# Performance work log

Hardware: AMD Instinct MI355X
Metric: run time of the kernel (lower is better)

## Reference

```python
"""Hybrid autoregressive decoder trunk (DEPTH identical layers).

Per layer:
  h = RMSNorm(x)
  one combined input projection of h, columns partitioned into
    [MLA q-latent | MLA kv-latent | MLA shared rope key | HGRN2 q | HGRN2 forget | HGRN2 input | HGRN2 output gate | gate_A | gate_B]
  branch A: multi-head latent attention (low-rank q and kv, decoupled rotary key), causal softmax attention
  branch B: HGRN2 gated linear recurrence with state expansion (chunkwise), grouped RMSNorm and swish output gate
  merged = sigmoid(gate_A) * P_A(A) + sigmoid(gate_B) * P_B(B);  x = x + W_o merged
  x = x + W_down( silu(g) * u ),  [g, u] = causal depthwise conv3( W_up RMSNorm(x) )
Final RMSNorm.

Inputs: x (BATCH, SEQ, D_MODEL) float32, positions (BATCH, SEQ) int32, per-layer weights stacked on a leading DEPTH axis.
Output: (BATCH, SEQ, D_MODEL).
"""
import jax, jax.numpy as jnp
from jax import lax
import numpy as np

D_MODEL = 2048
BATCH = 1
SEQ = 8192
DEPTH = 4

MLA_HEADS = D_MODEL // 128
Q_LORA = 512
KV_LORA = 512
NOPE_DIM = 128
ROPE_DIM = 64
V_DIM = 128
ROPE_THETA = 10000.0
Q_BLOCK = 128
MASK_VALUE = -1e30
HGRN_HEADS = D_MODEL // 128
HGRN_DK = 128
HGRN_DV = 128
HGRN_K = HGRN_HEADS * HGRN_DK
HGRN_V = HGRN_HEADS * HGRN_DV
CHUNK = 64
MIN_FORGET = 1e-30
D_FF = ((8 * D_MODEL // 3 + 255) // 256) * 256
CONV_WIDTH = 3
EPS = 1e-6
IN_SPLITS = (Q_LORA, KV_LORA, ROPE_DIM, HGRN_K, HGRN_K, HGRN_V, HGRN_V, D_MODEL, D_MODEL)
IN_WIDTH = sum(IN_SPLITS)


def rmsnorm(x, g):
    xf = x.astype(jnp.float32)
    y = xf * lax.rsqrt(jnp.mean(xf * xf, axis=-1, keepdims=True) + EPS)
    return (y * g.astype(jnp.float32)).astype(x.dtype)


def rope_tables(positions):
    inv_freq = ROPE_THETA ** (-jnp.arange(0, ROPE_DIM, 2, dtype=jnp.float32) / ROPE_DIM)
    ang = positions.astype(jnp.float32)[..., None] * inv_freq
    return jnp.cos(ang)[:, :, None, :], jnp.sin(ang)[:, :, None, :]


def apply_rope(x, cos, sin):
    xf = x.astype(jnp.float32)
    x1, x2 = jnp.split(xf, 2, axis=-1)
    return jnp.concatenate([x1 * cos - x2 * sin, x2 * cos + x1 * sin], axis=-1).astype(x.dtype)


def causal_block_attention(q, k, v):
    B, S, H, Dqk = q.shape
    nb = S // Q_BLOCK
    scale = Dqk ** -0.5
    qb = q.reshape(B, nb, Q_BLOCK, H, Dqk).transpose(1, 0, 2, 3, 4)
    key_pos = jnp.arange(S)

    def one_block(args):
        q_blk, blk = args
        s = jnp.einsum('bqhd,bkhd->bhqk', q_blk, k).astype(jnp.float32) * scale
        q_pos = blk * Q_BLOCK + jnp.arange(Q_BLOCK)
        s = jnp.where(key_pos[None, :] <= q_pos[:, None], s, MASK_VALUE)
        p = jax.nn.softmax(s, axis=-1).astype(v.dtype)
        return jnp.einsum('bhqk,bkhd->bqhd', p, v)

    out = lax.map(one_block, (qb, jnp.arange(nb)))
    return out.transpose(1, 0, 2, 3, 4).reshape(B, S, H, v.shape[-1])


def hgrn2_chunkwise(q, k, log_f, v):
    B, S, H, DK = q.shape
    DV = v.shape[-1]
    nc = S // CHUNK

    def to_chunks(t):
        return t.astype(jnp.float32).reshape(B, nc, CHUNK, H, t.shape[-1]).transpose(1, 0, 3, 2, 4)

    qc, kc, gc, vc = to_chunks(q), to_chunks(k), to_chunks(log_f), to_chunks(v)
    causal = jnp.tril(jnp.ones((CHUNK, CHUNK), dtype=bool))[:, :, None]

    def step(state, inp):
        q_, k_, g_, v_ = inp
        b = jnp.cumsum(g_, axis=-2)
        diff = b[..., :, None, :] - b[..., None, :, :]
        decay = jnp.where(causal, jnp.exp(jnp.where(causal, diff, 0.0)), 0.0)
        scores = jnp.einsum('bhtd,bhsd,bhtsd->bhts', q_, k_, decay)
        o_intra = jnp.einsum('bhts,bhsv->bhtv', scores, v_)
        o_inter = jnp.einsum('bhtd,bhdv->bhtv', q_ * jnp.exp(b), state)
        b_last = b[..., -1:, :]
        k_dec = k_ * jnp.exp(b_last - b)
        new_state = state * jnp.exp(b_last[..., 0, :])[..., None] + jnp.einsum('bhsd,bhsv->bhdv', k_dec, v_)
        return new_state, o_intra + o_inter

    state0 = jnp.zeros((B, H, DK, DV), jnp.float32)
    _, out = lax.scan(step, state0, (qc, kc, gc, vc))
    return out.transpose(1, 0, 3, 2, 4).reshape(B, S, H, DV)


def causal_dwconv(u, w, b):
    S = u.shape[1]
    up = jnp.pad(u, ((0, 0), (CONV_WIDTH - 1, 0), (0, 0)))
    y = b
    for j in range(CONV_WIDTH):
        y = y + w[j] * up[:, j:j + S, :]
    return y


def setup_inputs(seed: int = 0) -> dict:
    key = jax.random.key(seed)
    ks = jax.random.split(key, 24)
    f32 = jnp.float32

    def nrm(k, shape, scale):
        return jax.random.normal(k, shape, f32) * scale

    def gain(k, shape):
        return 1.0 + 0.02 * jax.random.normal(k, shape, f32)

    res_scale = (2.0 * DEPTH) ** -0.5
    x = jax.random.normal(ks[0], (BATCH, SEQ, D_MODEL), f32)
    offsets = jax.random.randint(ks[1], (BATCH, 1), 0, 4096, dtype=jnp.int32)
    positions = offsets + jnp.arange(SEQ, dtype=jnp.int32)[None, :]
    return {
        "x": x,
        "positions": positions,
        "attn_norm_g": gain(ks[2], (DEPTH, D_MODEL)),
        "w_in": nrm(ks[3], (DEPTH, D_MODEL, IN_WIDTH), D_MODEL ** -0.5),
        "q_norm_g": gain(ks[4], (DEPTH, Q_LORA)),
        "w_uq": nrm(ks[5], (DEPTH, Q_LORA, MLA_HEADS * (NOPE_DIM + ROPE_DIM)), Q_LORA ** -0.5),
        "kv_norm_g": gain(ks[6], (DEPTH, KV_LORA)),
        "w_ukv": nrm(ks[7], (DEPTH, KV_LORA, MLA_HEADS * (NOPE_DIM + V_DIM)), KV_LORA ** -0.5),
        "hgrn_lb_logits": nrm(ks[8], (DEPTH, HGRN_K), 0.5),
        "hgrn_out_norm_g": gain(ks[9], (DEPTH, HGRN_DV)),
        "w_branch_a": nrm(ks[10], (DEPTH, MLA_HEADS * V_DIM, D_MODEL), (MLA_HEADS * V_DIM) ** -0.5),
        "w_branch_b": nrm(ks[11], (DEPTH, HGRN_V, D_MODEL), HGRN_V ** -0.5),
        "w_out": nrm(ks[12], (DEPTH, D_MODEL, D_MODEL), D_MODEL ** -0.5 * res_scale),
        "ffn_norm_g": gain(ks[13], (DEPTH, D_MODEL)),
        "w_up": nrm(ks[14], (DEPTH, D_MODEL, 2 * D_FF), D_MODEL ** -0.5),
        "conv_w": nrm(ks[15], (DEPTH, CONV_WIDTH, 2 * D_FF), CONV_WIDTH ** -0.5),
        "conv_b": nrm(ks[16], (DEPTH, 2 * D_FF), 0.01),
        "w_down": nrm(ks[17], (DEPTH, D_FF, D_MODEL), D_FF ** -0.5 * res_scale),
        "final_norm_g": gain(ks[18], (D_MODEL,)),
    }


def reference(x, positions, attn_norm_g, w_in, q_norm_g, w_uq, kv_norm_g, w_ukv, hgrn_lb_logits,
              hgrn_out_norm_g, w_branch_a, w_branch_b, w_out, ffn_norm_g, w_up, conv_w, conv_b,
              w_down, final_norm_g):
    B, S, _ = x.shape
    cos, sin = rope_tables(positions)
    p = jax.nn.softmax(hgrn_lb_logits.astype(jnp.float32), axis=0)
    lower_bounds = jnp.cumsum(p, axis=0) - p[0]
    split_points = [int(s) for s in np.cumsum(IN_SPLITS)[:-1]]

    for l in range(DEPTH):
        h = rmsnorm(x, attn_norm_g[l])
        proj = h @ w_in[l]
        c_q, c_kv, k_rope, hq, hf, hi, hg, gate_a, gate_b = jnp.split(proj, split_points, axis=-1)

        q = (rmsnorm(c_q, q_norm_g[l]) @ w_uq[l]).reshape(B, S, MLA_HEADS, NOPE_DIM + ROPE_DIM)
        kv = (rmsnorm(c_kv, kv_norm_g[l]) @ w_ukv[l]).reshape(B, S, MLA_HEADS, NOPE_DIM + V_DIM)
        q_nope, q_pe = q[..., :NOPE_DIM], q[..., NOPE_DIM:]
        k_nope, v = kv[..., :NOPE_DIM], kv[..., NOPE_DIM:]
        q_pe = apply_rope(q_pe, cos, sin)
        k_pe = jnp.broadcast_to(apply_rope(k_rope[:, :, None, :], cos, sin), (B, S, MLA_HEADS, ROPE_DIM))
        attn = causal_block_attention(jnp.concatenate([q_nope, q_pe], axis=-1),
                                      jnp.concatenate([k_nope, k_pe], axis=-1), v)
        attn = attn.reshape(B, S, MLA_HEADS * V_DIM)

        lb = lower_bounds[l]
        z = hf.astype(jnp.float32)
        forget = lb + (1.0 - lb) * jax.nn.sigmoid(z)
        log_f = jnp.log(jnp.maximum(forget, MIN_FORGET))
        k_in = 1.0 - forget
        rec = hgrn2_chunkwise(jax.nn.silu(hq).reshape(B, S, HGRN_HEADS, HGRN_DK),
                              k_in.reshape(B, S, HGRN_HEADS, HGRN_DK),
                              log_f.reshape(B, S, HGRN_HEADS, HGRN_DK),
                              hi.reshape(B, S, HGRN_HEADS, HGRN_DV)).astype(x.dtype)
        rec = rmsnorm(rec, hgrn_out_norm_g[l]) * jax.nn.silu(hg.reshape(B, S, HGRN_HEADS, HGRN_DV))
        rec = rec.reshape(B, S, HGRN_V)

        merged = (jax.nn.sigmoid(gate_a) * (attn @ w_branch_a[l])
                  + jax.nn.sigmoid(gate_b) * (rec @ w_branch_b[l]))
        x = x + merged @ w_out[l]

        h = rmsnorm(x, ffn_norm_g[l])
        u = causal_dwconv(h @ w_up[l], conv_w[l], conv_b[l])
        g, up = jnp.split(u, 2, axis=-1)
        x = x + (jax.nn.silu(g) * up) @ w_down[l]

    return rmsnorm(x, final_norm_g)
```

## Files before the change

kernel.hip:

```cpp
#include <hip/hip_runtime.h>
#include <cstdio>
#include <cstdint>
namespace pg8 {
#define PG8_LAS __attribute__((address_space(3)))
typedef unsigned short bf16_t;
typedef short bf16x8 __attribute__((ext_vector_type(8)));
typedef float f32x4 __attribute__((ext_vector_type(4)));
typedef unsigned u32x4 __attribute__((ext_vector_type(4)));
constexpr int BM = 256, BK = 64, HALF = 128, HTB = HALF * BK * 2  , STAGE_BYTES = 8 * HTB, NXCD = 8, WGM = 8;

__host__ __device__ __forceinline__ int lds_byte(int r, int c) { const int st = (r >> 4) * 2 + (c >> 5), rr = r & 15, cc = c & 31, ob = rr * 64 + cc * 2; return st * 1024 + (ob ^ (((ob >> 9) & 1) << 5)); }
__host__ __device__ __forceinline__ void stage_rc(int b, int& R, int& C) { const int st = b / 1024, sb = b % 1024, swz = sb ^ (((sb >> 9) & 1) << 5); R = (st >> 1) * 16 + swz / 64; C = (st & 1) * 32 + (swz % 64) / 2; }
__host__ __device__ __forceinline__ int perm32(int rho) { const int n = rho >> 4, i = rho & 15; return 8 * (i >> 2) + 4 * n + (i & 3); }

struct Unit { int pm, pn; };
struct Gemm { const bf16_t* A; const bf16_t* Bt; int M, N, K, lda, ldb; };

struct StaticOrder {
    int nM, nN, nwg, G, c;
    __host__ __device__ void init(int M, int N, int G_, int c_) { nM = M / BM; nN = N / BM; nwg = nM * nN; G = G_; c = c_; }
    __host__ __device__ bool next(int i, Unit& u) const {
        const long L = (long)i * G + c; if (L >= nwg) return false;
        int wgid = (int)L; { const int q = nwg / NXCD, r = nwg % NXCD, xcd = wgid % NXCD, off = wgid / NXCD; wgid = (xcd < r ? xcd * (q + 1) : r * (q + 1) + (xcd - r) * q) + off; }
        const int nig = WGM * nN, gid = wgid / nig, fm = gid * WGM, gsz = (nM - fm) < WGM ? (nM - fm) : WGM;
// ... 443 lines not shown
}
template <int KIND> __device__ __forceinline__ void transpose_item(const float* W, int K, int Nsrc, bf16* WT, const float* scale, LAS float* scr, int kb, int nb, int lane) {
    const int k0 = 64 * kb, n0 = 32 * nb, sc = srcmap<KIND>(n0 + (lane & 31));
#pragma unroll 8
    for (int i = 0; i < 32; ++i) { const int kk = 2 * i + (lane >> 5); float v = 0.f;
        if (sc >= 0) { v = ((const GAS float*)W)[(size_t)(k0 + kk) * Nsrc + sc]; if (scale) v *= ((const GAS float*)scale)[k0 + kk]; }
        scr[kk * 33 + (lane & 31)] = v; }
    LDS_WAIT(); asm volatile("" ::: "memory");
    const int c = lane & 7;
#pragma unroll
    for (int j = 0; j < 4; ++j) { const int n = (lane >> 3) + 8 * j; const LAS float* s = scr + (8 * c) * 33 + n;
        v4u o; o.x = pk2(s[0 * 33], s[1 * 33]); o.y = pk2(s[2 * 33], s[3 * 33]); o.z = pk2(s[4 * 33], s[5 * 33]); o.w = pk2(s[6 * 33], s[7 * 33]);
        *(GAS v4u*)(WT + (size_t)(n0 + n) * K + k0 + 8 * c) = o; }
    LDS_WAIT(); asm volatile("" ::: "memory");
}
__device__ __forceinline__ void rms_row_to_bf16(const float* xrow, const float* gain, bf16* orow, float* xcopy, int lane) {
    const GAS f32x4* xr = (const GAS f32x4*)xrow + lane;
    f32x4 v[8]; float s = 0.f;
#pragma unroll
    for (int j = 0; j < 8; ++j) { v[j] = xr[64 * j]; s += (v[j].x * v[j].x + v[j].y * v[j].y) + (v[j].z * v[j].z + v[j].w * v[j].w); }
    const float rstd = 1.0f / sqrtf(wave_sum(s) * (1.f / DM) + EPS);
    if (xcopy) { GAS f32x4* xc = (GAS f32x4*)xcopy + lane;
#pragma unroll
        for (int j = 0; j < 8; ++j) xc[64 * j] = v[j]; }
    GAS v2u* o8 = (GAS v2u*)orow + lane;
#pragma unroll
    for (int j = 0; j < 8; ++j) { const f32x4 g = *((const GAS f32x4*)gain + lane + 64 * j);
        v2u w; w.x = pk2(v[j].x * rstd * g.x, v[j].y * rstd * g.y); w.y = pk2(v[j].z * rstd * g.z, v[j].w * rstd * g.w); o8[64 * j] = w; }
}
__device__ __forceinline__ void rms_row_f32(float* xrow, const float* gain, int lane) {
// ... 179 lines not shown
            for (int d0 = 0; d0 < 4; ++d0) qr[8 + d0] = *(const bf16x8*)(QR + (size_t)q * 1024 + h * 64 + d0 * 16 + hi * 8);
            f32x16 o[4];
#pragma unroll
            for (int e = 0; e < 4; ++e)
#pragma unroll
                for (int r = 0; r < 16; ++r) o[e][r] = 0.f;
            float m = -__builtin_inff(), l = 0.f;
            for (int t = 0; t < NT; ++t) {
                VM_WAIT(); __syncthreads();
                if (t + 1 < NT) FA_ISSUE(t + 1, (t + 1) & 1);
                {
                    const LAS unsigned char* sb = lds + (t & 1) * STG;
                    f32x16 p0, p1;
#pragma unroll
                    for (int r = 0; r < 16; ++r) { p0[r] = 0.f; p1[r] = 0.f; }
#pragma unroll
                    for (int d0 = 0; d0 < 12; ++d0) { const bf16x8 k0 = *(const LAS bf16x8*)(sb + kfo + d0 * 2048), k1 = *(const LAS bf16x8*)(sb + kfo + d0 * 2048 + 512);
                        p0 = __builtin_amdgcn_mfma_f32_32x32x16_bf16(k0, qr[d0], p0, 0, 0, 0); p1 = __builtin_amdgcn_mfma_f32_32x32x16_bf16(k1, qr[d0], p1, 0, 0, 0); }
                    if (64 * t + 63 > qw) {
                        const int kb = 64 * t + 8 * hi - q;
#pragma unroll
                        for (int r = 0; r < 16; ++r) { const int dk = kb + 16 * (r >> 3) + (r & 7); if (dk > 0) p0[r] = -__builtin_inff(); if (dk + 32 > 0) p1[r] = -__builtin_inff(); }
                    }
                    float mx = fmaxf(p0[0], p1[0]);
#pragma unroll
                    for (int r = 1; r < 16; ++r) mx = fmaxf(mx, fmaxf(p0[r], p1[r]));
                    mx = hmax(mx);
                    { const float mn = fmaxf(m, mx), alpha = __builtin_amdgcn_exp2f(m - mn); m = mn; l *= alpha;
#pragma unroll
                        for (int e = 0; e < 4; ++e)
#pragma unroll
                            for (int r = 0; r < 16; ++r) o[e][r] *= alpha; }
                    float ps = 0.f;
// ... 29 lines not shown
constexpr int L_TOT = 0, L_KT = 4096;
constexpr int L_QA = 4096, L_QB = 20480, L_KA0 = 28672, L_KA1 = 36864, L_SSP = 53248;
__device__ __forceinline__ float log2_(float x) { return __builtin_amdgcn_logf(x); }
__device__ __forceinline__ float exp2_(float x) { return __builtin_amdgcn_exp2f(x); }
__device__ __forceinline__ bf16x8 pk8(const f32x16& p, int b) {
    v4u w; w.x = pg8::cvt_pk_bf16(p[b], p[b + 1]); w.y = pg8::cvt_pk_bf16(p[b + 2], p[b + 3]); w.z = pg8::cvt_pk_bf16(p[b + 4], p[b + 5]); w.w = pg8::cvt_pk_bf16(p[b + 6], p[b + 7]);
    return __builtin_bit_cast(bf16x8, w);
}
#define HG_GATES(HFp, lbv, t0, h) \
    float kk[16], bl[16]; { float run_ = 0.f; const float* zp_ = (HFp) + (size_t)((t0) + 16 * tg) * 2048 + (h) * 128 + d; \
      _Pragma("unroll") for (int i = 0; i < 16; ++i) { const float z_ = zp_[(size_t)i * 2048]; const float f_ = (lbv) + (1.f - (lbv)) * sigm(z_); kk[i] = 1.f - f_; run_ += log2_(fmaxf(f_, 1e-30f)); bl[i] = run_; } }

__device__ __forceinline__ void pass1(unsigned char* ws, LAS unsigned char* lds, int layer, int vcu, int G) {
    int tid = threadIdx.x; asm volatile("" : "+v"(tid));
    const int lane = tid & 63, w = __builtin_amdgcn_readfirstlane(tid >> 6), d = tid & 127, tg = tid >> 7, r32 = lane & 31, hi = lane >> 5;
    const float* HF = (const float*)(ws + WS_HF); const bf16* VTH = (const bf16*)(ws + WS_VTH); float* HU = (float*)(ws + WS_HU); float* GAM = (float*)(ws + WS_RRAW);
    const float* LB = (const float*)(ws + WS_LB) + layer * 2048;
    LAS float* tot = (LAS float*)(lds + L_TOT); LAS unsigned char* KT = lds + L_KT;
    const int fsw = (d >> 1) & 7, fsr = (r32 >> 1) & 7, et = w >> 1, dt0 = 2 * (w & 1);
    for (int unit = vcu; unit < NH * 128; unit += G) {
        const int h = unit >> 7, c = unit & 127, t0 = c * 64;
        const float lb = LB[h * 128 + d];
        HG_GATES(HF, lb, t0, h);
        tot[tg * 128 + d] = bl[15];
        __syncthreads();
        float pre = 0.f, all = 0.f;
#pragma unroll
        for (int j = 0; j < 4; ++j) { const float v = tot[j * 128 + d]; pre += (j < tg) ? v : 0.f; all += v; }
        { float kh[16];
#pragma unroll
          for (int i = 0; i < 16; ++i) kh[i] = kk[i] * exp2_(all - (pre + bl[i]));
          v4u c0, c1; c0.x = pk2(kh[0], kh[1]); c0.y = pk2(kh[2], kh[3]); c0.z = pk2(kh[4], kh[5]); c0.w = pk2(kh[6], kh[7]);
          c1.x = pk2(kh[8], kh[9]); c1.y = pk2(kh[10], kh[11]); c1.z = pk2(kh[12], kh[13]); c1.w = pk2(kh[14], kh[15]);
          *(LAS v4u*)(KT + d * 128 + (((2 * tg) ^ fsw) << 4)) = c0; *(LAS v4u*)(KT + d * 128 + (((2 * tg + 1) ^ fsw) << 4)) = c1; }
        if (tg == 0) GAM[(size_t)(h * 128 + c) * 128 + d] = exp2_(all);
        bf16x8 af[4];
#pragma unroll
        for (int ks = 0; ks < 4; ++ks) af[ks] = *(const bf16x8*)(VTH + (size_t)(h * 128 + 32 * et + r32) * S_ + t0 + 16 * ks + 8 * hi);
        __syncthreads();
#pragma unroll
        for (int dd = 0; dd < 2; ++dd) { const int dt = dt0 + dd; f32x16 acc;
#pragma unroll
            for (int r = 0; r < 16; ++r) acc[r] = 0.f;
#pragma unroll
            for (int ks = 0; ks < 4; ++ks) { const bf16x8 bq = *(const LAS bf16x8*)(KT + (32 * dt + r32) * 128 + (((2 * ks + hi) ^ fsr) << 4)); acc = __builtin_amdgcn_mfma_f32_32x32x16_bf16(af[ks], bq, acc, 0, 0, 0); }
            float* up = HU + ((size_t)(h * 128 + c) * 128 + 32 * et + 4 * hi) * 128 + 32 * dt + r32;
#pragma unroll
            for (int r = 0; r < 16; ++r) up[(size_t)((r & 3) + 8 * (r >> 2)) * 128] = acc[r]; }
        __syncthreads();
    }
}
__device__ __forceinline__ void scan(unsigned char* ws, int gtid, int nthr) {
    const float* HU = (const float*)(ws + WS_HU); const float* GAM = (const float*)(ws + WS_RRAW); bf16* HS = (bf16*)(ws + WS_HS);
    for (int idx = gtid; idx < NH * 128 * 64; idx += nthr) {
        const int h = idx >> 13, e = (idx >> 6) & 127, d = 2 * (idx & 63);
        float s0 = 0.f, s1 = 0.f;
#pragma unroll 8
        for (int c = 0; c < 128; ++c) { const size_t base = ((size_t)(h * 128 + c) * 128 + e) * 128 + d;
            *(unsigned*)(HS + base) = pk2(s0, s1);
            const f32x2 u = *(const f32x2*)(HU + base), gm = *(const f32x2*)(GAM + (size_t)(h * 128 + c) * 128 + d);
            s0 = gm.x * s0 + u.x; s1 = gm.y * s1 + u.y; }
    }
}
__device__ __forceinline__ void pass3(unsigned char* ws, LAS unsigned char* lds, const float* gain, int layer, int vcu, int G) {
    int tid = threadIdx.x; asm volatile("" : "+v"(tid));
    const int lane = tid & 63, w = __builtin_amdgcn_readfirstlane(tid >> 6), d = tid & 127, tg = tid >> 7, r32 = lane & 31, hi = lane >> 5;
    const float* HF = (const float*)(ws + WS_HF); const bf16* HQ = (const bf16*)(ws + WS_HQ); const bf16* HG = (const bf16*)(ws + WS_HG); const bf16* VTH = (const bf16*)(ws + WS_VTH);
    const bf16* HS = (const bf16*)(ws + WS_HS); bf16* REC = (bf16*)(ws + WS_REC); const float* LB = (const float*)(ws + WS_LB) + layer * 2048;
    LAS float* tot = (LAS float*)(lds + L_TOT); LAS float* SSP = (LAS float*)(lds + L_SSP);
    const int et = w & 3, tb = w >> 2, pr = (r32 & 0x13) | ((r32 & 4) << 1) | ((r32 & 8) >> 1);
    const int eo = (d >> 3) * 16, ei = (d & 7) * 2;
    for (int unit = vcu; unit < NH * 128; unit += G) {
        const int h = unit >> 7, c = unit & 127, t0 = c * 64;
        const float lb = LB[h * 128 + d];
        HG_GATES(HF, lb, t0, h);
        float qv[16];
// ... 51 lines not shown
        ss += __shfl_xor(ss, 32);
        if (hi == 0) SSP[(tb * 4 + et) * 32 + r32] = ss;
        __syncthreads();
        const float rstd = 1.0f / sqrtf((SSP[(tb * 4 + 0) * 32 + r32] + SSP[(tb * 4 + 1) * 32 + r32] + SSP[(tb * 4 + 2) * 32 + r32] + SSP[(tb * 4 + 3) * 32 + r32]) * (1.f / 128.f) + EPS);
        { const size_t ro = (size_t)(t0 + 32 * tb + r32) * 2048 + h * 128 + 32 * et + 4 * hi;
#pragma unroll
          for (int g4 = 0; g4 < 4; ++g4) { const f32x4 gn = *(const GAS f32x4*)(gain + 32 * et + 4 * hi + 8 * g4); const v2u hv = *(const v2u*)(HG + ro + 8 * g4);
              v2u ov; ov.x = pk2(o[4 * g4] * rstd * gn.x * bflo(hv.x), o[4 * g4 + 1] * rstd * gn.y * bfhi(hv.x)); ov.y = pk2(o[4 * g4 + 2] * rstd * gn.z * bflo(hv.y), o[4 * g4 + 3] * rstd * gn.w * bfhi(hv.y));
              *(v2u*)(REC + ro + 8 * g4) = ov; } }
        __syncthreads();
    }
}
#undef HG_GATES
}

#ifndef NAIVE_ATTN
#define NAIVE_ATTN 0
#endif
#ifndef NAIVE_HGRN
#define NAIVE_HGRN 0
#endif
struct Args { const float* in[19]; float* out; unsigned char* ws; };
enum { I_X = 0, I_POS, I_ANG, I_WIN, I_QNG, I_WUQ, I_KVNG, I_WUKV, I_LBL, I_HONG, I_WA, I_WB, I_WO, I_FNG, I_WUP, I_CW, I_CB, I_WDN, I_FING };

__global__ void __launch_bounds__(NTHR, 2) mk_fwd(Args args) {
    extern __shared__ __attribute__((aligned(16))) unsigned char lds_raw[];
    LAS unsigned char* lds = (LAS unsigned char*)lds_raw;
    const int tid = threadIdx.x, lane = tid & 63, wave = __builtin_amdgcn_readfirstlane(tid >> 6);
    const int G = gridDim.x, bx = blockIdx.x, vcu = (G % 8 == 0) ? (bx % 8) * (G / 8) + bx / 8 : bx;
    const int gw = vcu * NWAVES + wave, ngw = G * NWAVES;
    unsigned char* ws = args.ws;
    for (int u = tid; u < (LDS_BYTES - LDSCTL_OFF) / 4; u += NTHR) ((LAS unsigned*)(lds + LDSCTL_OFF))[u] = 0u;
    __syncthreads();
    XcdBarrier bar = xcd_barrier_post((unsigned*)(ws + WS_CTL) + CW_BAR, (volatile LAS unsigned*)(lds + MISC_OFF) + 8);
    float* X = args.out;
    if (tid < 19) ((LAS unsigned long long*)(lds + MISC_OFF + 128))[tid] = ((const __attribute__((address_space(4))) unsigned long long*)__builtin_amdgcn_kernarg_segment_ptr())[tid];
    __syncthreads();
#define INP(i) ((const float*)(((unsigned long long)(unsigned)__builtin_amdgcn_readfirstlane((int)(((LAS const unsigned long long*)(lds + MISC_OFF + 128))[i] >> 32)) << 32) | (unsigned long long)(unsigned)__builtin_amdgcn_readfirstlane((int)(unsigned)((LAS const unsigned long long*)(lds + MISC_OFF + 128))[i])))

    {
        LAS float* scr = (LAS float*)(lds + RING_OFF + wave * 16384);
        constexpr int I_IN = 32 * (WINR / 32), I_UQ = 8 * 96, I_K = 8 * 64, I_V = 8 * 64, I_SQ = 32 * 64, I_UP = 32 * 352, I_DN = 88 * 64;
        constexpr int PER_LAYER = I_IN + I_UQ + I_K + I_V + 3 * I_SQ + I_UP + I_DN;
        for (int it = gw; it < DEPTH * PER_LAYER; it += ngw) {
            const int l = it / PER_LAYER; int r = it % PER_LAYER;
            unsigned char* wl = ws + WS_W + (size_t)l * LW;
            if (r < I_IN) { transpose_item<1>(INP(I_WIN) + (size_t)l * DM * INW, DM, INW, (bf16*)(wl + LW_IN), nullptr, scr, r / (WINR / 32), r % (WINR / 32), lane); continue; } r -= I_IN;
            if (r < I_UQ) { transpose_item<2>(INP(I_WUQ) + (size_t)l * QL * 3072, QL, 3072, (bf16*)(wl + LW_UQ), INP(I_QNG) + l * QL, scr, r / 96, r % 96, lane); continue; } r -= I_UQ;
            if (r < I_K) { transpose_item<3>(INP(I_WUKV) + (size_t)l * KVL * 4096, KVL, 4096, (bf16*)(wl + LW_K), INP(I_KVNG) + l * KVL, scr, r / 64, r % 64, lane); continue; } r -= I_K;
            if (r < I_V) { transpose_item<4>(INP(I_WUKV) + (size_t)l * KVL * 4096, KVL, 4096, (bf16*)(wl + LW_V), INP(I_KVNG) + l * KVL, scr, r / 64, r % 64, lane); continue; } r -= I_V;
            if (r < I_SQ) { transpose_item<0>(INP(I_WA) + (size_t)l * DM * DM, DM, DM, (bf16*)(wl + LW_A), nullptr, scr, r / 64, r % 64, lane); continue; } r -= I_SQ;
            if (r < I_SQ) { transpose_item<0>(INP(I_WB) + (size_t)l * DM * DM, DM, DM, (bf16*)(wl + LW_B), nullptr, scr, r / 64, r % 64, lane); continue; } r -= I_SQ;
            if (r < I_SQ) { transpose_item<0>(INP(I_WO) + (size_t)l * DM * DM, DM, DM, (bf16*)(wl + LW_O), nullptr, scr, r / 64, r % 64, lane); continue; } r -= I_SQ;
            if (r < I_UP) { transpose_item<5>(INP(I_WUP) + (size_t)l * DM * DFF2, DM, DFF2, (bf16*)(wl + LW_UP), nullptr, scr, r / 352, r % 352, lane); continue; } r -= I_UP;
            transpose_item<0>(INP(I_WDN) + (size_t)l * DFF * DM, DFF, DM, (bf16*)(wl + LW_DN), nullptr, scr, r / 64, r % 64, lane);
        }
        { const GAS int* pos = (const GAS int*)INP(I_POS); float* COS = (float*)(ws + WS_COS); float* SIN = (float*)(ws + WS_SIN);
          for (int i = vcu * NTHR + tid; i < S_ * 32; i += G * NTHR) { const float ang = (float)pos[i >> 5] * c_invf[i & 31]; float sn, cs; sincos_f64(ang, sn, cs); COS[i] = cs; SIN[i] = sn; } }
        { const GAS float* lg = (const GAS float*)INP(I_LBL); float* LB = (float*)(ws + WS_LB);
          for (int c = vcu * NTHR + tid; c < 2048; c += G * NTHR) { const float a0 = lg[c], a1 = lg[2048 + c], a2 = lg[4096 + c], a3 = lg[6144 + c];
              const float mx = fmaxf(fmaxf(a0, a1), fmaxf(a2, a3)); const float e0 = expf(a0 - mx), e1 = expf(a1 - mx), e2 = expf(a2 - mx), e3 = expf(a3 - mx); const float inv = 1.f / (e0 + e1 + e2 + e3);
              LB[c] = 0.f; LB[2048 + c] = e1 * inv; LB[4096 + c] = (e1 + e2) * inv; LB[6144 + c] = (e1 + e2 + e3) * inv; } }
        for (int m = gw; m < S_; m += ngw) rms_row_to_bf16(INP(I_X) + (size_t)m * DM, INP(I_ANG), (bf16*)(ws + WS_XN) + (size_t)m * DM, X + (size_t)m * DM, lane);
    }
    xcd_barrier(bar);

    for (int l = 0; l < DEPTH; ++l) {
        unsigned char* wl = ws + WS_W + (size_t)l * LW;
#define lane_l ({ int l_ = lane; asm volatile("" : "+v"(l_)); l_; })
        unsigned char* wsl = ws; int Gl = G, bxl = bx, gwl = gw, ngwl = ngw, vcul = vcu; float* Xl = X;
        asm volatile("" : "+s"(wsl), "+s"(Gl), "+s"(bxl), "+s"(gwl), "+s"(ngwl), "+s"(vcul), "+s"(Xl));
        { pg8::Gemm g{(const pg8::bf16_t*)(wsl + WS_XN), (const pg8::bf16_t*)(wl + LW_IN), S_, NNAT, DM, DM, DM}; pg8::StaticOrder S; S.init(S_, NNAT, Gl, bxl);
          pg8::EpiIn E{wsl}; pg8::gemm_phase<pg8::EpiIn, pg8::StaticOrder, true, true>(lds + RING_OFF, g, S, E); }
        { pg8::Gemm g{(const pg8::bf16_t*)(wl + LW_IN) + (size_t)NNAT * DM, (const pg8::bf16_t*)(wsl + WS_XN), 2048, S_, DM, DM, DM}; pg8::StaticOrder S; S.init(2048, S_, Gl, bxl);
          pg8::EpiStore E{(pg8::bf16_t*)(wsl + WS_VTH), S_}; pg8::gemm_phase<pg8::EpiStore, pg8::StaticOrder, true, true>(lds + RING_OFF, g, S, E); }
        xcd_barrier(bar);
        for (int m = gwl; m < S_; m += ngwl) latent_norm_row((bf16*)(wsl + WS_CQKV) + (size_t)m * 1024, lane_l);
        xcd_barrier(bar);
        { pg8::Gemm g{(const pg8::bf16_t*)(wsl + WS_CQKV), (const pg8::bf16_t*)(wl + LW_UQ), S_, 3072, QL, 1024, QL}; pg8::StaticOrder S; S.init(S_, 3072, Gl, bxl);
          pg8::EpiQ E{wsl}; pg8::gemm_phase<pg8::EpiQ, pg8::StaticOrder, true, true>(lds + RING_OFF, g, S, E); }
        { pg8::Gemm g{(const pg8::bf16_t*)(wsl + WS_CQKV) + 512, (const pg8::bf16_t*)(wl + LW_K), S_, 2048, KVL, 1024, KVL}; pg8::StaticOrder S; S.init(S_, 2048, Gl, bxl);
          pg8::EpiStore E{(pg8::bf16_t*)(wsl + WS_KN), 2048}; pg8::gemm_phase<pg8::EpiStore, pg8::StaticOrder, true, true>(lds + RING_OFF, g, S, E); }
        { pg8::Gemm g{(const pg8::bf16_t*)(wl + LW_V), (const pg8::bf16_t*)(wsl + WS_CQKV) + 512, 2048, S_, KVL, KVL, 1024}; pg8::StaticOrder S; S.init(2048, S_, Gl, bxl);
          pg8::EpiStore E{(pg8::bf16_t*)(wsl + WS_VT), S_}; pg8::gemm_phase<pg8::EpiStore, pg8::StaticOrder, true, true>(lds + RING_OFF, g, S, E); }
#if NAIVE_HGRN
        hgrn_naive(wsl, l, gwl, ngwl, lane_l);
        xcd_barrier(bar);
#else
        hg::pass1(wsl, lds + RING_OFF, l, vcul, Gl);
        xcd_barrier(bar);
        hg::scan(wsl, vcul * NTHR + (int)threadIdx.x, Gl * NTHR);
        xcd_barrier(bar);
#endif
#if NAIVE_ATTN
        attn_naive(wsl, (LAS float*)(lds + RING_OFF) + wave * 192, gwl, ngwl, lane_l);
#else
        fa::attn_fast(wsl, lds + RING_OFF, vcul, Gl);
#endif
#if NAIVE_HGRN
        hgrn_normgate(wsl, INP(I_HONG) + l * 128, gwl, ngwl, lane_l);
#else
        hg::pass3(wsl, lds + RING_OFF, INP(I_HONG) + l * 128, l, vcul, Gl);
#endif
        xcd_barrier(bar);
        { pg8::Gemm g{(const pg8::bf16_t*)(wsl + WS_ATT), (const pg8::bf16_t*)(wl + LW_A), S_, DM, DM, DM, DM}; pg8::StaticOrder S; S.init(S_, DM, Gl, bxl);
          pg8::EpiGateA E{wsl}; pg8::gemm_phase<pg8::EpiGateA, pg8::StaticOrder, true, true>(lds + RING_OFF, g, S, E); }
        { pg8::Gemm g{(const pg8::bf16_t*)(wsl + WS_REC), (const pg8::bf16_t*)(wl + LW_B), S_, DM, DM, DM, DM}; pg8::StaticOrder S; S.init(S_, DM, Gl, bxl);
          pg8::EpiGateB E{wsl}; pg8::gemm_phase<pg8::EpiGateB, pg8::StaticOrder, true, true>(lds + RING_OFF, g, S, E); }
        xcd_barrier(bar);
        { pg8::Gemm g{(const pg8::bf16_t*)(wsl + WS_MRG), (const pg8::bf16_t*)(wl + LW_O), S_, DM, DM, DM, DM}; pg8::StaticOrder S; S.init(S_, DM, Gl, bxl);
          pg8::EpiRes E{Xl}; pg8::gemm_phase<pg8::EpiRes, pg8::StaticOrder, true, true>(lds + RING_OFF, g, S, E); }
        xcd_barrier(bar);
        for (int m = gwl; m < S_; m += ngwl) rms_row_to_bf16(Xl + (size_t)m * DM, INP(I_FNG) + l * DM, (bf16*)(wsl + WS_XN) + (size_t)m * DM, nullptr, lane_l);
        xcd_barrier(bar);
        { pg8::Gemm g{(const pg8::bf16_t*)(wsl + WS_XN), (const pg8::bf16_t*)(wl + LW_UP), S_, DFF2, DM, DM, DM}; pg8::StaticOrder S; S.init(S_, DFF2, Gl, bxl);
          pg8::EpiStore E{(pg8::bf16_t*)(wsl + WS_U), DFF2}; pg8::gemm_phase<pg8::EpiStore, pg8::StaticOrder, true, true>(lds + RING_OFF, g, S, E); }
        xcd_barrier(bar);
        conv_gate(wsl, INP(I_CW) + (size_t)l * 3 * DFF2, INP(I_CB) + (size_t)l * DFF2, gwl, ngwl, lane_l);
        xcd_barrier(bar);
        { pg8::Gemm g{(const pg8::bf16_t*)(wsl + WS_ACT), (const pg8::bf16_t*)(wl + LW_DN), S_, DM, DFF, DFF, DFF}; pg8::StaticOrder S; S.init(S_, DM, Gl, bxl);
          pg8::EpiRes E{Xl}; pg8::gemm_phase<pg8::EpiRes, pg8::StaticOrder, true, true>(lds + RING_OFF, g, S, E); }
        xcd_barrier(bar);
        if (l + 1 < DEPTH) { for (int m = gwl; m < S_; m += ngwl) rms_row_to_bf16(Xl + (size_t)m * DM, INP(I_ANG) + (l + 1) * DM, (bf16*)(wsl + WS_XN) + (size_t)m * DM, nullptr, lane_l);
            xcd_barrier(bar); }
        else { for (int m = gwl; m < S_; m += ngwl) rms_row_f32(Xl + (size_t)m * DM, INP(I_FING), lane_l); }
    }
}

#undef lane_l
extern "C" void kernel_launch(void* const* d_in, const int* in_sizes, int n_in, void* d_out, int out_size, void* d_ws, size_t ws_size, hipStream_t stream) {
    static int grid = 0;
    if (grid == 0) {
        if (n_in != 19 || in_sizes[0] != S_ * DM || out_size != S_ * DM || ws_size < WS_END) { fprintf(stderr, "kernel_launch: shape/workspace mismatch (n_in %d, in0 %d, out %d, ws %zu need %zu)\n", n_in, n_in > 0 ? in_sizes[0] : -1, out_size, ws_size, (size_t)WS_END); grid = -1; return; }
        int dev = 0, cus = 0, per_cu = 0;
        if (hipGetDevice(&dev) != hipSuccess || hipDeviceGetAttribute(&cus, hipDeviceAttributeMultiprocessorCount, dev) != hipSuccess) { grid = -1; return; }
        if (hipFuncSetAttribute((const void*)mk_fwd, hipFuncAttributeMaxDynamicSharedMemorySize, LDS_BYTES) != hipSuccess) { fprintf(stderr, "kernel_launch: hipFuncSetAttribute failed\n"); grid = -1; return; }
        if (hipOccupancyMaxActiveBlocksPerMultiprocessor(&per_cu, (const void*)mk_fwd, NTHR, LDS_BYTES) != hipSuccess || per_cu < 1) { fprintf(stderr, "kernel_launch: occupancy query reports %d blocks per CU\n", per_cu); }
        (void)hipGetLastError();
        grid = cus;
// ... 9 lines not shown
```

Baseline: 8.890 ms.

## Pipeline weight transpose loads, software-pipeline attention K loads, store HGRN partials in bf16

The weight-transpose prologue is rewritten as a two-deep software pipeline: the next item's global loads are issued before the current item is processed through LDS. In the attention QK loop, LDS fragment loads are double-buffered and interleaved with MFMAs using sched_barrier fences. The HGRN chunk partial states (HU) are stored as bf16 instead of fp32, halving the scan's traffic at some precision cost. PROBE-controlled repetition macros are also added for timing experiments, but they default to one repetition.

```diff
diff --git a/kernel.hip b/kernel.hip
--- a/kernel.hip
+++ b/kernel.hip
@@ -481,6 +481,11 @@
         *(GAS v4u*)(WT + (size_t)(n0 + n) * K + k0 + 8 * c) = o; }
     LDS_WAIT(); asm volatile("" ::: "memory");
 }
+
+struct TItem { const float* src; const float* scale; bf16* dst; int K, Nsrc, k0, n0, sc; };
+__device__ __forceinline__ int srcmap_rt(int kind, int n) {
+    switch (kind) { case 1: return srcmap<1>(n); case 2: return srcmap<2>(n); case 3: return srcmap<3>(n); case 4: return srcmap<4>(n); case 5: return srcmap<5>(n); default: return n; }
+}
 __device__ __forceinline__ void rms_row_to_bf16(const float* xrow, const float* gain, bf16* orow, float* xcopy, int lane) {
     const GAS f32x4* xr = (const GAS f32x4*)xrow + lane;
     f32x4 v[8]; float s = 0.f;
@@ -690,9 +695,22 @@
                     f32x16 p0, p1;
 #pragma unroll
                     for (int r = 0; r < 16; ++r) { p0[r] = 0.f; p1[r] = 0.f; }
-#pragma unroll
-                    for (int d0 = 0; d0 < 12; ++d0) { const bf16x8 k0 = *(const LAS bf16x8*)(sb + kfo + d0 * 2048), k1 = *(const LAS bf16x8*)(sb + kfo + d0 * 2048 + 512);
-                        p0 = __builtin_amdgcn_mfma_f32_32x32x16_bf16(k0, qr[d0], p0, 0, 0, 0); p1 = __builtin_amdgcn_mfma_f32_32x32x16_bf16(k1, qr[d0], p1, 0, 0, 0); }
+                    {
+#define FA_KLD(g, A0, A1, B0, B1) do { A0 = *(const LAS bf16x8*)(sb + kfo + (2 * (g)) * 2048); A1 = *(const LAS bf16x8*)(sb + kfo + (2 * (g)) * 2048 + 512); \
+                                       B0 = *(const LAS bf16x8*)(sb + kfo + (2 * (g) + 1) * 2048); B1 = *(const LAS bf16x8*)(sb + kfo + (2 * (g) + 1) * 2048 + 512); } while (0)
+#define FA_KMM(g, A0, A1, B0, B1) do { p0 = __builtin_amdgcn_mfma_f32_32x32x16_bf16(A0, qr[2 * (g)], p0, 0, 0, 0); p1 = __builtin_amdgcn_mfma_f32_32x32x16_bf16(A1, qr[2 * (g)], p1, 0, 0, 0); \
+                                       p0 = __builtin_amdgcn_mfma_f32_32x32x16_bf16(B0, qr[2 * (g) + 1], p0, 0, 0, 0); p1 = __builtin_amdgcn_mfma_f32_32x32x16_bf16(B1, qr[2 * (g) + 1], p1, 0, 0, 0); } while (0)
+                        bf16x8 xa0, xa1, xb0, xb1, ya0, ya1, yb0, yb1;
+                        FA_KLD(0, xa0, xa1, xb0, xb1); __builtin_amdgcn_sched_barrier(0);
+                        FA_KLD(1, ya0, ya1, yb0, yb1); __builtin_amdgcn_sched_barrier(0); FA_KMM(0, xa0, xa1, xb0, xb1); __builtin_amdgcn_sched_barrier(0);
+                        FA_KLD(2, xa0, xa1, xb0, xb1); __builtin_amdgcn_sched_barrier(0); FA_KMM(1, ya0, ya1, yb0, yb1); __builtin_amdgcn_sched_barrier(0);
+                        FA_KLD(3, ya0, ya1, yb0, yb1); __builtin_amdgcn_sched_barrier(0); FA_KMM(2, xa0, xa1, xb0, xb1); __builtin_amdgcn_sched_barrier(0);
+                        FA_KLD(4, xa0, xa1, xb0, xb1); __builtin_amdgcn_sched_barrier(0); FA_KMM(3, ya0, ya1, yb0, yb1); __builtin_amdgcn_sched_barrier(0);
+                        FA_KLD(5, ya0, ya1, yb0, yb1); __builtin_amdgcn_sched_barrier(0); FA_KMM(4, xa0, xa1, xb0, xb1); __builtin_amdgcn_sched_barrier(0);
+                        FA_KMM(5, ya0, ya1, yb0, yb1);
+#undef FA_KLD
+#undef FA_KMM
+                    }
                     if (64 * t + 63 > qw) {
                         const int kb = 64 * t + 8 * hi - q;
 #pragma unroll
@@ -752,7 +770,7 @@
 __device__ __forceinline__ void pass1(unsigned char* ws, LAS unsigned char* lds, int layer, int vcu, int G) {
     int tid = threadIdx.x; asm volatile("" : "+v"(tid));
     const int lane = tid & 63, w = __builtin_amdgcn_readfirstlane(tid >> 6), d = tid & 127, tg = tid >> 7, r32 = lane & 31, hi = lane >> 5;
-    const float* HF = (const float*)(ws + WS_HF); const bf16* VTH = (const bf16*)(ws + WS_VTH); float* HU = (float*)(ws + WS_HU); float* GAM = (float*)(ws + WS_RRAW);
+    const float* HF = (const float*)(ws + WS_HF); const bf16* VTH = (const bf16*)(ws + WS_VTH); bf16* HU = (bf16*)(ws + WS_HU); float* GAM = (float*)(ws + WS_RRAW);
     const float* LB = (const float*)(ws + WS_LB) + layer * 2048;
     LAS float* tot = (LAS float*)(lds + L_TOT); LAS unsigned char* KT = lds + L_KT;
     const int fsw = (d >> 1) & 7, fsr = (r32 >> 1) & 7, et = w >> 1, dt0 = 2 * (w & 1);
@@ -782,22 +800,22 @@
             for (int r = 0; r < 16; ++r) acc[r] = 0.f;
 #pragma unroll
             for (int ks = 0; ks < 4; ++ks) { const bf16x8 bq = *(const LAS bf16x8*)(KT + (32 * dt + r32) * 128 + (((2 * ks + hi) ^ fsr) << 4)); acc = __builtin_amdgcn_mfma_f32_32x32x16_bf16(af[ks], bq, acc, 0, 0, 0); }
-            float* up = HU + ((size_t)(h * 128 + c) * 128 + 32 * et + 4 * hi) * 128 + 32 * dt + r32;
-#pragma unroll
-            for (int r = 0; r < 16; ++r) up[(size_t)((r & 3) + 8 * (r >> 2)) * 128] = acc[r]; }
+            bf16* up = HU + ((size_t)(h * 128 + c) * 128 + 32 * et + 4 * hi) * 128 + 32 * dt + r32;
+#pragma unroll
+            for (int r = 0; r < 16; ++r) up[(size_t)((r & 3) + 8 * (r >> 2)) * 128] = (bf16)f2bf(acc[r]); }
         __syncthreads();
     }
 }
 __device__ __forceinline__ void scan(unsigned char* ws, int gtid, int nthr) {
-    const float* HU = (const float*)(ws + WS_HU); const float* GAM = (const float*)(ws + WS_RRAW); bf16* HS = (bf16*)(ws + WS_HS);
+    const bf16* HU = (const bf16*)(ws + WS_HU); const float* GAM = (const float*)(ws + WS_RRAW); bf16* HS = (bf16*)(ws + WS_HS);
     for (int idx = gtid; idx < NH * 128 * 64; idx += nthr) {
         const int h = idx >> 13, e = (idx >> 6) & 127, d = 2 * (idx & 63);
         float s0 = 0.f, s1 = 0.f;
 #pragma unroll 8
         for (int c = 0; c < 128; ++c) { const size_t base = ((size_t)(h * 128 + c) * 128 + e) * 128 + d;
             *(unsigned*)(HS + base) = pk2(s0, s1);
-            const f32x2 u = *(const f32x2*)(HU + base), gm = *(const f32x2*)(GAM + (size_t)(h * 128 + c) * 128 + d);
-            s0 = gm.x * s0 + u.x; s1 = gm.y * s1 + u.y; }
+            const unsigned u = *(const unsigned*)(HU + base); const f32x2 gm = *(const f32x2*)(GAM + (size_t)(h * 128 + c) * 128 + d);
+            s0 = gm.x * s0 + bflo(u); s1 = gm.y * s1 + bfhi(u); }
     }
 }
 __device__ __forceinline__ void pass3(unsigned char* ws, LAS unsigned char* lds, const float* gain, int layer, int vcu, int G) {
@@ -879,6 +897,11 @@
 #undef HG_GATES
 }
 
+#ifndef PROBE
+#define PROBE 0
+#endif
+#define REPS(k) (((PROBE >> (k)) & 1) + 1)
+#define XBAR(b) do { for (int rb_ = 0; rb_ < REPS(8); ++rb_) xcd_barrier(b); } while (0)
 #ifndef NAIVE_ATTN
 #define NAIVE_ATTN 0
 #endif
@@ -903,23 +926,45 @@
     __syncthreads();
 #define INP(i) ((const float*)(((unsigned long long)(unsigned)__builtin_amdgcn_readfirstlane((int)(((LAS const unsigned long long*)(lds + MISC_OFF + 128))[i] >> 32)) << 32) | (unsigned long long)(unsigned)__builtin_amdgcn_readfirstlane((int)(unsigned)((LAS const unsigned long long*)(lds + MISC_OFF + 128))[i])))
 
-    {
+    for (int rep = 0; rep < REPS(4); ++rep) {
         LAS float* scr = (LAS float*)(lds + RING_OFF + wave * 16384);
         constexpr int I_IN = 32 * (WINR / 32), I_UQ = 8 * 96, I_K = 8 * 64, I_V = 8 * 64, I_SQ = 32 * 64, I_UP = 32 * 352, I_DN = 88 * 64;
         constexpr int PER_LAYER = I_IN + I_UQ + I_K + I_V + 3 * I_SQ + I_UP + I_DN;
-        for (int it = gw; it < DEPTH * PER_LAYER; it += ngw) {
-            const int l = it / PER_LAYER; int r = it % PER_LAYER;
-            unsigned char* wl = ws + WS_W + (size_t)l * LW;
-            if (r < I_IN) { transpose_item<1>(INP(I_WIN) + (size_t)l * DM * INW, DM, INW, (bf16*)(wl + LW_IN), nullptr, scr, r / (WINR / 32), r % (WINR / 32), lane); continue; } r -= I_IN;
-            if (r < I_UQ) { transpose_item<2>(INP(I_WUQ) + (size_t)l * QL * 3072, QL, 3072, (bf16*)(wl + LW_UQ), INP(I_QNG) + l * QL, scr, r / 96, r % 96, lane); continue; } r -= I_UQ;
-            if (r < I_K) { transpose_item<3>(INP(I_WUKV) + (size_t)l * KVL * 4096, KVL, 4096, (bf16*)(wl + LW_K), INP(I_KVNG) + l * KVL, scr, r / 64, r % 64, lane); continue; } r -= I_K;
-            if (r < I_V) { transpose_item<4>(INP(I_WUKV) + (size_t)l * KVL * 4096, KVL, 4096, (bf16*)(wl + LW_V), INP(I_KVNG) + l * KVL, scr, r / 64, r % 64, lane); continue; } r -= I_V;
-            if (r < I_SQ) { transpose_item<0>(INP(I_WA) + (size_t)l * DM * DM, DM, DM, (bf16*)(wl + LW_A), nullptr, scr, r / 64, r % 64, lane); continue; } r -= I_SQ;
-            if (r < I_SQ) { transpose_item<0>(INP(I_WB) + (size_t)l * DM * DM, DM, DM, (bf16*)(wl + LW_B), nullptr, scr, r / 64, r % 64, lane); continue; } r -= I_SQ;
-            if (r < I_SQ) { transpose_item<0>(INP(I_WO) + (size_t)l * DM * DM, DM, DM, (bf16*)(wl + LW_O), nullptr, scr, r / 64, r % 64, lane); continue; } r -= I_SQ;
-            if (r < I_UP) { transpose_item<5>(INP(I_WUP) + (size_t)l * DM * DFF2, DM, DFF2, (bf16*)(wl + LW_UP), nullptr, scr, r / 352, r % 352, lane); continue; } r -= I_UP;
-            transpose_item<0>(INP(I_WDN) + (size_t)l * DFF * DM, DFF, DM, (bf16*)(wl + LW_DN), nullptr, scr, r / 64, r % 64, lane);
-        }
+        const float* p_win = INP(I_WIN); const float* p_wuq = INP(I_WUQ); const float* p_wukv = INP(I_WUKV); const float* p_wa = INP(I_WA); const float* p_wb = INP(I_WB);
+        const float* p_wo = INP(I_WO); const float* p_wup = INP(I_WUP); const float* p_wdn = INP(I_WDN); const float* p_qg = INP(I_QNG); const float* p_kvg = INP(I_KVNG);
+#define T_DECODE(it, T) do { const int l_ = (it) / PER_LAYER; int r_ = (it) % PER_LAYER; unsigned char* wl_ = ws + WS_W + (size_t)l_ * LW; int kind_, nblk_; (T).scale = nullptr; \
+        if (r_ < I_IN) { kind_ = 1; nblk_ = WINR / 32; (T).src = p_win + (size_t)l_ * DM * INW; (T).K = DM; (T).Nsrc = INW; (T).dst = (bf16*)(wl_ + LW_IN); } \
+        else if ((r_ -= I_IN) < I_UQ) { kind_ = 2; nblk_ = 96; (T).src = p_wuq + (size_t)l_ * QL * 3072; (T).K = QL; (T).Nsrc = 3072; (T).dst = (bf16*)(wl_ + LW_UQ); (T).scale = p_qg + l_ * QL; } \
+        else if ((r_ -= I_UQ) < I_K) { kind_ = 3; nblk_ = 64; (T).src = p_wukv + (size_t)l_ * KVL * 4096; (T).K = KVL; (T).Nsrc = 4096; (T).dst = (bf16*)(wl_ + LW_K); (T).scale = p_kvg + l_ * KVL; } \
+        else if ((r_ -= I_K) < I_V) { kind_ = 4; nblk_ = 64; (T).src = p_wukv + (size_t)l_ * KVL * 4096; (T).K = KVL; (T).Nsrc = 4096; (T).dst = (bf16*)(wl_ + LW_V); (T).scale = p_kvg + l_ * KVL; } \
+        else if ((r_ -= I_V) < I_SQ) { kind_ = 0; nblk_ = 64; (T).src = p_wa + (size_t)l_ * DM * DM; (T).K = DM; (T).Nsrc = DM; (T).dst = (bf16*)(wl_ + LW_A); } \
+        else if ((r_ -= I_SQ) < I_SQ) { kind_ = 0; nblk_ = 64; (T).src = p_wb + (size_t)l_ * DM * DM; (T).K = DM; (T).Nsrc = DM; (T).dst = (bf16*)(wl_ + LW_B); } \
+        else if ((r_ -= I_SQ) < I_SQ) { kind_ = 0; nblk_ = 64; (T).src = p_wo + (size_t)l_ * DM * DM; (T).K = DM; (T).Nsrc = DM; (T).dst = (bf16*)(wl_ + LW_O); } \
+        else if ((r_ -= I_SQ) < I_UP) { kind_ = 5; nblk_ = 352; (T).src = p_wup + (size_t)l_ * DM * DFF2; (T).K = DM; (T).Nsrc = DFF2; (T).dst = (bf16*)(wl_ + LW_UP); } \
+        else { r_ -= I_UP; kind_ = 0; nblk_ = 64; (T).src = p_wdn + (size_t)l_ * DFF * DM; (T).K = DFF; (T).Nsrc = DM; (T).dst = (bf16*)(wl_ + LW_DN); } \
+        (T).k0 = 64 * (r_ / nblk_); (T).n0 = 32 * (r_ % nblk_); (T).sc = srcmap_rt(kind_, (T).n0 + (lane & 31)); } while (0)
+#define T_LOAD(T, V) do { const GAS float* sp_ = (const GAS float*)(T).src + (size_t)((T).k0 + (lane >> 5)) * (T).Nsrc + ((T).sc >= 0 ? (T).sc : 0); \
+        _Pragma("unroll") for (int i = 0; i < 32; ++i) (V)[i] = sp_[(size_t)(2 * i) * (T).Nsrc]; } while (0)
+#define T_PROC(T, V) do { const bool z_ = (T).sc < 0; \
+        if ((T).scale) { const GAS float* gp_ = (const GAS float*)(T).scale + (T).k0 + (lane >> 5); _Pragma("unroll") for (int i = 0; i < 32; ++i) (V)[i] *= gp_[2 * i]; } \
+        _Pragma("unroll") for (int i = 0; i < 32; ++i) scr[(2 * i + (lane >> 5)) * 33 + (lane & 31)] = z_ ? 0.f : (V)[i]; \
+        LDS_WAIT(); asm volatile("" ::: "memory"); \
+        { const int c_ = lane & 7; _Pragma("unroll") for (int j = 0; j < 4; ++j) { const int n_ = (lane >> 3) + 8 * j; const LAS float* s_ = scr + (8 * c_) * 33 + n_; \
+            v4u o_; o_.x = pk2(s_[0 * 33], s_[1 * 33]); o_.y = pk2(s_[2 * 33], s_[3 * 33]); o_.z = pk2(s_[4 * 33], s_[5 * 33]); o_.w = pk2(s_[6 * 33], s_[7 * 33]); \
+            *(GAS v4u*)((T).dst + (size_t)((T).n0 + n_) * (T).K + (T).k0 + 8 * c_) = o_; } } \
+        LDS_WAIT(); asm volatile("" ::: "memory"); } while (0)
+        { TItem ta, tb; float va[32], vb[32]; int it = gw; const int NIT = DEPTH * PER_LAYER;
+          if (it < NIT) { T_DECODE(it, ta); T_LOAD(ta, va); }
+          while (it < NIT) {
+              const int it1 = it + ngw; if (it1 < NIT) { T_DECODE(it1, tb); T_LOAD(tb, vb); }
+              T_PROC(ta, va);
+              if (it1 >= NIT) break;
+              const int it2 = it1 + ngw; if (it2 < NIT) { T_DECODE(it2, ta); T_LOAD(ta, va); }
+              T_PROC(tb, vb);
+              it = it2; } }
+#undef T_DECODE
+#undef T_LOAD
+#undef T_PROC
         { const GAS int* pos = (const GAS int*)INP(I_POS); float* COS = (float*)(ws + WS_COS); float* SIN = (float*)(ws + WS_SIN);
           for (int i = vcu * NTHR + tid; i < S_ * 32; i += G * NTHR) { const float ang = (float)pos[i >> 5] * c_invf[i & 31]; float sn, cs; sincos_f64(ang, sn, cs); COS[i] = cs; SIN[i] = sn; } }
         { const GAS float* lg = (const GAS float*)INP(I_LBL); float* LB = (float*)(ws + WS_LB);
@@ -928,66 +973,73 @@
               LB[c] = 0.f; LB[2048 + c] = e1 * inv; LB[4096 + c] = (e1 + e2) * inv; LB[6144 + c] = (e1 + e2 + e3) * inv; } }
         for (int m = gw; m < S_; m += ngw) rms_row_to_bf16(INP(I_X) + (size_t)m * DM, INP(I_ANG), (bf16*)(ws + WS_XN) + (size_t)m * DM, X + (size_t)m * DM, lane);
     }
-    xcd_barrier(bar);
+    XBAR(bar);
 
     for (int l = 0; l < DEPTH; ++l) {
         unsigned char* wl = ws + WS_W + (size_t)l * LW;
 #define lane_l ({ int l_ = lane; asm volatile("" : "+v"(l_)); l_; })
-        unsigned char* wsl = ws; int Gl = G, bxl = bx, gwl = gw, ngwl = ngw, vcul = vcu; float* Xl = X;
-        asm volatile("" : "+s"(wsl), "+s"(Gl), "+s"(bxl), "+s"(gwl), "+s"(ngwl), "+s"(vcul), "+s"(Xl));
+        GAS unsigned char* wsg_ = (GAS unsigned char*)ws; GAS float* xg_ = (GAS float*)X; int Gl = G, bxl = bx, gwl = gw, ngwl = ngw, vcul = vcu;
+        asm volatile("" : "+s"(wsg_), "+s"(Gl), "+s"(bxl), "+s"(gwl), "+s"(ngwl), "+s"(vcul), "+s"(xg_));
+        unsigned char* wsl = (unsigned char*)wsg_; float* Xl = (float*)xg_;
+        for (int rep = 0; rep < REPS(1); ++rep)
         { pg8::Gemm g{(const pg8::bf16_t*)(wsl + WS_XN), (const pg8::bf16_t*)(wl + LW_IN), S_, NNAT, DM, DM, DM}; pg8::StaticOrder S; S.init(S_, NNAT, Gl, bxl);
           pg8::EpiIn E{wsl}; pg8::gemm_phase<pg8::EpiIn, pg8::StaticOrder, true, true>(lds + RING_OFF, g, S, E); }
         { pg8::Gemm g{(const pg8::bf16_t*)(wl + LW_IN) + (size_t)NNAT * DM, (const pg8::bf16_t*)(wsl + WS_XN), 2048, S_, DM, DM, DM}; pg8::StaticOrder S; S.init(2048, S_, Gl, bxl);
           pg8::EpiStore E{(pg8::bf16_t*)(wsl + WS_VTH), S_}; pg8::gemm_phase<pg8::EpiStore, pg8::StaticOrder, true, true>(lds + RING_OFF, g, S, E); }
-        xcd_barrier(bar);
-        for (int m = gwl; m < S_; m += ngwl) latent_norm_row((bf16*)(wsl + WS_CQKV) + (size_t)m * 1024, lane_l);
-        xcd_barrier(bar);
+        XBAR(bar);
+        for (int rep = 0; rep < REPS(3); ++rep) for (int m = gwl; m < S_; m += ngwl) latent_norm_row((bf16*)(wsl + WS_CQKV) + (size_t)m * 1024, lane_l);
+        XBAR(bar);
+        for (int rep = 0; rep < REPS(6); ++rep) {
         { pg8::Gemm g{(const pg8::bf16_t*)(wsl + WS_CQKV), (const pg8::bf16_t*)(wl + LW_UQ), S_, 3072, QL, 1024, QL}; pg8::StaticOrder S; S.init(S_, 3072, Gl, bxl);
           pg8::EpiQ E{wsl}; pg8::gemm_phase<pg8::EpiQ, pg8::StaticOrder, true, true>(lds + RING_OFF, g, S, E); }
         { pg8::Gemm g{(const pg8::bf16_t*)(wsl + WS_CQKV) + 512, (const pg8::bf16_t*)(wl + LW_K), S_, 2048, KVL, 1024, KVL}; pg8::StaticOrder S; S.init(S_, 2048, Gl, bxl);
           pg8::EpiStore E{(pg8::bf16_t*)(wsl + WS_KN), 2048}; pg8::gemm_phase<pg8::EpiStore, pg8::StaticOrder, true, true>(lds + RING_OFF, g, S, E); }
         { pg8::Gemm g{(const pg8::bf16_t*)(wl + LW_V), (const pg8::bf16_t*)(wsl + WS_CQKV) + 512, 2048, S_, KVL, KVL, 1024}; pg8::StaticOrder S; S.init(2048, S_, Gl, bxl);
           pg8::EpiStore E{(pg8::bf16_t*)(wsl + WS_VT), S_}; pg8::gemm_phase<pg8::EpiStore, pg8::StaticOrder, true, true>(lds + RING_OFF, g, S, E); }
+        }
 #if NAIVE_HGRN
         hgrn_naive(wsl, l, gwl, ngwl, lane_l);
-        xcd_barrier(bar);
+        XBAR(bar);
 #else
-        hg::pass1(wsl, lds + RING_OFF, l, vcul, Gl);
-        xcd_barrier(bar);
-        hg::scan(wsl, vcul * NTHR + (int)threadIdx.x, Gl * NTHR);
-        xcd_barrier(bar);
+        for (int rep = 0; rep < REPS(2); ++rep) hg::pass1(wsl, lds + RING_OFF, l, vcul, Gl);
+        XBAR(bar);
+        for (int rep = 0; rep < REPS(2); ++rep) hg::scan(wsl, vcul * NTHR + (int)threadIdx.x, Gl * NTHR);
+        XBAR(bar);
 #endif
 #if NAIVE_ATTN
         attn_naive(wsl, (LAS float*)(lds + RING_OFF) + wave * 192, gwl, ngwl, lane_l);
 #else
-        fa::attn_fast(wsl, lds + RING_OFF, vcul, Gl);
+        for (int rep = 0; rep < REPS(0); ++rep) fa::attn_fast(wsl, lds + RING_OFF, vcul, Gl);
 #endif
 #if NAIVE_HGRN
         hgrn_normgate(wsl, INP(I_HONG) + l * 128, gwl, ngwl, lane_l);
 #else
-        hg::pass3(wsl, lds + RING_OFF, INP(I_HONG) + l * 128, l, vcul, Gl);
+        for (int rep = 0; rep < REPS(2); ++rep) hg::pass3(wsl, lds + RING_OFF, INP(I_HONG) + l * 128, l, vcul, Gl);
 #endif
-        xcd_barrier(bar);
+        XBAR(bar);
+        for (int rep = 0; rep < REPS(7); ++rep) {
         { pg8::Gemm g{(const pg8::bf16_t*)(wsl + WS_ATT), (const pg8::bf16_t*)(wl + LW_A), S_, DM, DM, DM, DM}; pg8::StaticOrder S; S.init(S_, DM, Gl, bxl);
           pg8::EpiGateA E{wsl}; pg8::gemm_phase<pg8::EpiGateA, pg8::StaticOrder, true, true>(lds + RING_OFF, g, S, E); }
         { pg8::Gemm g{(const pg8::bf16_t*)(wsl + WS_REC), (const pg8::bf16_t*)(wl + LW_B), S_, DM, DM, DM, DM}; pg8::StaticOrder S; S.init(S_, DM, Gl, bxl);
           pg8::EpiGateB E{wsl}; pg8::gemm_phase<pg8::EpiGateB, pg8::StaticOrder, true, true>(lds + RING_OFF, g, S, E); }
-        xcd_barrier(bar);
+        }
+        XBAR(bar);
         { pg8::Gemm g{(const pg8::bf16_t*)(wsl + WS_MRG), (const pg8::bf16_t*)(wl + LW_O), S_, DM, DM, DM, DM}; pg8::StaticOrder S; S.init(S_, DM, Gl, bxl);
           pg8::EpiRes E{Xl}; pg8::gemm_phase<pg8::EpiRes, pg8::StaticOrder, true, true>(lds + RING_OFF, g, S, E); }
-        xcd_barrier(bar);
-        for (int m = gwl; m < S_; m += ngwl) rms_row_to_bf16(Xl + (size_t)m * DM, INP(I_FNG) + l * DM, (bf16*)(wsl + WS_XN) + (size_t)m * DM, nullptr, lane_l);
-        xcd_barrier(bar);
+        XBAR(bar);
+        for (int rep = 0; rep < REPS(3); ++rep) for (int m = gwl; m < S_; m += ngwl) rms_row_to_bf16(Xl + (size_t)m * DM, INP(I_FNG) + l * DM, (bf16*)(wsl + WS_XN) + (size_t)m * DM, nullptr, lane_l);
+        XBAR(bar);
+        for (int rep = 0; rep < REPS(5); ++rep)
         { pg8::Gemm g{(const pg8::bf16_t*)(wsl + WS_XN), (const pg8::bf16_t*)(wl + LW_UP), S_, DFF2, DM, DM, DM}; pg8::StaticOrder S; S.init(S_, DFF2, Gl, bxl);
           pg8::EpiStore E{(pg8::bf16_t*)(wsl + WS_U), DFF2}; pg8::gemm_phase<pg8::EpiStore, pg8::StaticOrder, true, true>(lds + RING_OFF, g, S, E); }
-        xcd_barrier(bar);
-        conv_gate(wsl, INP(I_CW) + (size_t)l * 3 * DFF2, INP(I_CB) + (size_t)l * DFF2, gwl, ngwl, lane_l);
-        xcd_barrier(bar);
+        XBAR(bar);
+        for (int rep = 0; rep < REPS(3); ++rep) conv_gate(wsl, INP(I_CW) + (size_t)l * 3 * DFF2, INP(I_CB) + (size_t)l * DFF2, gwl, ngwl, lane_l);
+        XBAR(bar);
         { pg8::Gemm g{(const pg8::bf16_t*)(wsl + WS_ACT), (const pg8::bf16_t*)(wl + LW_DN), S_, DM, DFF, DFF, DFF}; pg8::StaticOrder S; S.init(S_, DM, Gl, bxl);
           pg8::EpiRes E{Xl}; pg8::gemm_phase<pg8::EpiRes, pg8::StaticOrder, true, true>(lds + RING_OFF, g, S, E); }
-        xcd_barrier(bar);
-        if (l + 1 < DEPTH) { for (int m = gwl; m < S_; m += ngwl) rms_row_to_bf16(Xl + (size_t)m * DM, INP(I_ANG) + (l + 1) * DM, (bf16*)(wsl + WS_XN) + (size_t)m * DM, nullptr, lane_l);
-            xcd_barrier(bar); }
+        XBAR(bar);
+        if (l + 1 < DEPTH) { for (int rep = 0; rep < REPS(3); ++rep) for (int m = gwl; m < S_; m += ngwl) rms_row_to_bf16(Xl + (size_t)m * DM, INP(I_ANG) + (l + 1) * DM, (bf16*)(wsl + WS_XN) + (size_t)m * DM, nullptr, lane_l);
+            XBAR(bar); }
         else { for (int m = gwl; m < S_; m += ngwl) rms_row_f32(Xl + (size_t)m * DM, INP(I_FING), lane_l); }
     }
 }
```

Measured after the change: 8.487 ms. 4.5% less time.
